# Kernel optimization log

Hardware: AMD Instinct MI355X
Metric: run time of the kernel (lower is better)

## Reference

```python
import jax
import jax.numpy as jnp
from jax import lax

D_MODEL = 2048
BATCH = 8
SEQ = 2048
DEPTH = 2

GRID_W = 64
CTX_LEN = 256
N_BRANCH = 4
BRANCH_W = D_MODEL // 4
FN_GROUPS = 4
FN_W = BRANCH_W
NA_HEADS = 8
NA_DH = BRANCH_W // NA_HEADS
NA_KH = 8
NA_KW = 16
NA_SCALE = NA_DH ** -0.5
MLA_HEADS = 4
MLA_NOPE = 128
MLA_ROPE = 64
MLA_V = BRANCH_W // MLA_HEADS
MLA_QLORA = D_MODEL // 4
MLA_KVLORA = D_MODEL // 8
MLA_SCALE = (MLA_NOPE + MLA_ROPE) ** -0.5
RW_DH = 64
RW_HEADS = BRANCH_W // RW_DH
RW_W = RW_HEADS * RW_DH
RW_DECAY_LORA = 32
RW_AAA_LORA = 32
RW_GATE_LORA = 96
RW_GN_EPS = 64e-5
N_EXPERTS = 16
EXPERT_FF = D_MODEL // 2
CAPACITY_FACTOR = 2
ROPE_THETA = 10000.0
NORM_EPS = 1e-6
Q_BLOCK = 128
NEG_INF = -1e30
F32 = jnp.float32

RW_KS_SPEC = (('k', RW_W), ('v', RW_W), ('wf', RW_DECAY_LORA), ('wb', RW_DECAY_LORA),
              ('af', RW_AAA_LORA), ('ab', RW_AAA_LORA))
RW_QS_SPEC = (('r', RW_W), ('g', RW_GATE_LORA))
RW_KS = 2 * RW_W + 2 * RW_DECAY_LORA + 2 * RW_AAA_LORA
RW_QS = RW_W + RW_GATE_LORA
KEY_SPEC = (('na_k', NA_HEADS * NA_DH), ('na_v', NA_HEADS * NA_DH), ('mla_ckv', MLA_KVLORA),
            ('mla_kpe', MLA_ROPE), ('rw_ks', RW_KS))
QUERY_SPEC = (('na_q', NA_HEADS * NA_DH), ('mla_cq', MLA_QLORA), ('rw_qs', RW_QS), ('fn', FN_W),
              ('gate', N_BRANCH * D_MODEL))
KEY_COLS = 2 * NA_HEADS * NA_DH + MLA_KVLORA + MLA_ROPE + RW_KS
Z_COLS = KEY_COLS + NA_HEADS * NA_DH + MLA_QLORA + RW_QS + FN_W + N_BRANCH * D_MODEL


def _split(z, spec):
    out, off = {}, 0
    for name, width in spec:
        out[name] = z[..., off:off + width]
        off += width
    return out


def _rmsnorm(x, g):
    xf = x.astype(F32)
    y = xf * lax.rsqrt(jnp.mean(xf * xf, axis=-1, keepdims=True) + NORM_EPS)
    return (y * g.astype(F32)).astype(x.dtype)


def _modulate(x, g, shift, scale):
    return _rmsnorm(x, g) * (1 + scale) + shift


def _heads(t, n_heads, gain=None):
    t = t.reshape(t.shape[0], t.shape[1], n_heads, -1)
    return t if gain is None else _rmsnorm(t, gain)


def _rope_1d(x, pos):
    half = x.shape[-1] // 2
    freqs = ROPE_THETA ** (-jnp.arange(half, dtype=F32) / half)
    ang = pos.astype(F32)[:, None] * freqs[None, :]
    cos, sin = jnp.cos(ang)[None, :, None, :], jnp.sin(ang)[None, :, None, :]
    xf = x.astype(F32)
    x1, x2 = xf[..., :half], xf[..., half:]
    return jnp.concatenate([x1 * cos - x2 * sin, x1 * sin + x2 * cos], -1).astype(x.dtype)


def _rope_2d(x, prow, pcol):
    half = x.shape[-1] // 2
    return jnp.concatenate([_rope_1d(x[..., :half], prow), _rope_1d(x[..., half:], pcol)], -1)


def _rope_pe(t, prow, pcol):
    return jnp.concatenate([t[..., :MLA_NOPE], _rope_2d(t[..., MLA_NOPE:], prow, pcol)], -1)


def _softmax_attn(q, k, v, scale):
    s = jnp.einsum('bqhd,bkhd->bhqk', q, k).astype(F32) * scale
    p = jax.nn.softmax(s, axis=-1).astype(v.dtype)
    return jnp.einsum('bhqk,bkhd->bqhd', p, v)


def _blocked_attn(q, k, v, scale):
    B, L, H, d = q.shape
    qb = jnp.moveaxis(q.reshape(B, L // Q_BLOCK, Q_BLOCK, H, d), 1, 0)
    o = lax.map(lambda qi: _softmax_attn(qi, k, v, scale), qb)
    return jnp.moveaxis(o, 0, 1).reshape(B, L, H, v.shape[-1])


def _neigh_attn_latent(q, k, v, kc, vc, rpb):
    B, L, H, dh = q.shape
    rows = L // GRID_W
    kh = min(NA_KH, rows)
    r = jnp.arange(rows)
    col = jnp.arange(GRID_W)
    rs = jnp.clip(r - kh // 2, 0, rows - kh)
    band = rs[:, None] + jnp.arange(kh)[None, :]
    cs = jnp.clip(col - NA_KW // 2, 0, GRID_W - NA_KW)
    valid = (col[None, :] >= cs[:, None]) & (col[None, :] < cs[:, None] + NA_KW)
    dr_idx = band - r[:, None] + NA_KH - 1
    dc_idx = jnp.clip(col[None, :] - col[:, None] + NA_KW - 1, 0, 2 * NA_KW - 2)
    bias = rpb.astype(F32)[:, dr_idx[:, None, :, None], dc_idx[None, :, None, :]]
    bias = jnp.where(valid[None, None, :, None, :], bias, NEG_INF)
    qg = q.reshape(B, rows, GRID_W, H, dh)
    kb = k.reshape(B, rows, GRID_W, H, dh)[:, band]
    vb = v.reshape(B, rows, GRID_W, H, dh)[:, band]
    s_loc = jnp.einsum('brqhd,brikhd->bhrqik', qg, kb).astype(F32) * NA_SCALE + bias[None]
    s_ctx = jnp.einsum('brqhd,bmhd->bhrqm', qg, kc).astype(F32) * NA_SCALE
    n_loc = kh * GRID_W
    s = jnp.concatenate([s_loc.reshape(B, H, rows, GRID_W, n_loc), s_ctx], axis=-1)
    p = jax.nn.softmax(s, axis=-1).astype(v.dtype)
    p_loc = p[..., :n_loc].reshape(B, H, rows, GRID_W, kh, GRID_W)
    o = (jnp.einsum('bhrqik,brikhd->brqhd', p_loc, vb)
         + jnp.einsum('bhrqm,bmhd->brqhd', p[..., n_loc:], vc))
    return o.reshape(B, L, H, dh)


def _mla_q(cq, p, prow=None, pcol=None):
    B, N, _ = cq.shape
    q = (_rmsnorm(cq, p['mla_cq_norm']) @ p['mla_w_uq']).reshape(B, N, MLA_HEADS, MLA_NOPE + MLA_ROPE)
    q = _rmsnorm(q, p['mla_q_norm'])
    return q if prow is None else _rope_pe(q, prow, pcol)


def _mla_kv(ckv, kpe, p, prow=None, pcol=None):
    B, N, _ = ckv.shape
    kv = (_rmsnorm(ckv, p['mla_ckv_norm']) @ p['mla_w_ukv']).reshape(B, N, MLA_HEADS, MLA_NOPE + MLA_V)
    k_pe = jnp.broadcast_to(kpe[:, :, None, :], (B, N, MLA_HEADS, MLA_ROPE))
    k = _rmsnorm(jnp.concatenate([kv[..., :MLA_NOPE], k_pe], axis=-1), p['mla_k_norm'])
    if prow is not None:
        k = _rope_pe(k, prow, pcol)
    return k, kv[..., MLA_NOPE:]


def _fourier(zf):
    B, N, _ = zf.shape
    g = zf.astype(F32).reshape(B, N, FN_GROUPS, FN_W // FN_GROUPS).transpose(0, 2, 1, 3)
    y = jnp.real(jnp.fft.fft2(g, norm='ortho'))
    return y.transpose(0, 2, 1, 3).reshape(B, N, FN_W).astype(zf.dtype)


def _shift_mix(z, mu):
    zp = jnp.pad(z, ((0, 0), (1, 1), (0, 0)))
    sh = 0.5 * (zp[:, :-2] + zp[:, 2:])
    return z + (sh - z) * mu


def _rwkv_prepare(zks, p):
    B, N, _ = zks.shape
    s = _split(zks.astype(F32), RW_KS_SPEC)
    hd = lambda t: t.reshape(B, N, RW_HEADS, RW_DH)
    k = s['k']
    v = hd(s['v'])
    kk = hd(k * p['rw_k_k'])
    kk = kk / jnp.maximum(jnp.sqrt(jnp.sum(kk * kk, axis=-1, keepdims=True)), 1e-12)
    dirs = []
    for d, (wn, an) in enumerate((('wf', 'af'), ('wb', 'ab'))):
        w = p['rw_w0'][d] + jnp.tanh(s[wn]) @ p['rw_w2'][d]
        decay = jnp.exp(-jnp.exp(-jax.nn.softplus(-w) - 0.5))
        a = jax.nn.sigmoid(p['rw_a0'][d] + s[an] @ p['rw_a2'][d])
        kd = k * (1.0 + (a - 1.0) * p['rw_k_a'])
        dirs.append((hd(decay), kk * hd(a), hd(kd)))
    return v, kk, dirs


def _wkv7(S0, decay, kk, b, k, v, r=None, reverse=False):
    seq = [jnp.moveaxis(t, 1, 0) for t in (decay, kk, b, k, v)]
    if r is not None:
        seq.append(jnp.moveaxis(r, 1, 0))

    def step(S, xs):
        w_t, kk_t, b_t, k_t, v_t = xs[:5]
        sa = jnp.einsum('bhvk,bhk->bhv', S, kk_t)
        S = S * w_t[:, :, None, :] - sa[..., None] * b_t[:, :, None, :] + v_t[..., None] * k_t[:, :, None, :]
        y = jnp.einsum('bhvk,bhk->bhv', S, xs[5]) if r is not None else None
        return S, y

    S, ys = lax.scan(step, S0, tuple(seq), reverse=reverse)
    return S, (None if r is None else jnp.moveaxis(ys, 0, 1))


def _rwkv_out(y, r, k_sum, v, g_lora, p):
    B, N = y.shape[:2]
    mu = jnp.mean(y, axis=-1, keepdims=True)
    var = jnp.mean(jnp.square(y - mu), axis=-1, keepdims=True)
    yn = ((y - mu) * lax.rsqrt(var + RW_GN_EPS)).reshape(B, N, RW_W) * p['rw_ln_w'] + p['rw_ln_b']
    bonus = jnp.sum(r * k_sum * p['rw_r_k'], axis=-1, keepdims=True) * v
    gate = jax.nn.sigmoid(g_lora) @ p['rw_g2']
    return (yn + bonus.reshape(B, N, RW_W)) * gate


def _rwkv_branch(zks, zqs, zks_c, zqs_c, p):
    B = zks.shape[0]
    v, kk, dirs = _rwkv_prepare(_shift_mix(zks, p['rw_mu_ks']), p)
    vc, kkc, dirs_c = _rwkv_prepare(_shift_mix(zks_c, p['rw_mu_ks']), p)
    qs = _split(_shift_mix(zqs, p['rw_mu_qs']).astype(F32), RW_QS_SPEC)
    r = qs['r'].reshape(B, -1, RW_HEADS, RW_DH)
    if zqs_c is not None:
        qsc = _split(_shift_mix(zqs_c, p['rw_mu_qs']).astype(F32), RW_QS_SPEC)
        rc = qsc['r'].reshape(B, -1, RW_HEADS, RW_DH)
    else:
        qsc, rc = None, None
    S0 = jnp.zeros((B, RW_HEADS, RW_DH, RW_DH), F32)
    ys, ycs = [], []
    for d, reverse in enumerate((False, True)):
        decay_c, b_c, k_c = dirs_c[d]
        S_c, y_c = _wkv7(S0, decay_c, kkc, b_c, k_c, vc, rc, reverse)
        decay_l, b_l, k_l = dirs[d]
        _, y_l = _wkv7(S_c, decay_l, kk, b_l, k_l, v, r, reverse)
        ys.append(y_l)
        ycs.append(y_c)
    out = _rwkv_out(ys[0] + ys[1], r, dirs[0][2] + dirs[1][2], v, qs['g'], p).astype(zks.dtype)
    if rc is None:
        return out, None
    out_c = _rwkv_out(ycs[0] + ycs[1], rc, dirs_c[0][2] + dirs_c[1][2], vc, qsc['g'], p).astype(zks.dtype)
    return out, out_c


def _merge(branches, gate_cols, w_br, w_out):
    B, N, _ = gate_cols.shape
    gates = jax.nn.sigmoid(gate_cols.astype(F32)).astype(gate_cols.dtype).reshape(B, N, N_BRANCH, D_MODEL)
    acc = gates[:, :, 0] * (branches[0] @ w_br[0])
    for i in range(1, N_BRANCH):
        acc = acc + gates[:, :, i] * (branches[i] @ w_br[i])
    return acc @ w_out


def _mixer(h, hc, p, ctx_out):
    B, L, _ = h.shape
# ... rest of the reference not shown
```

## Files before the change

### kernel.hip

```cpp
#include <hip/hip_runtime.h>
#include <stdint.h>
#include <stdio.h>
#include <string.h>

#define LAS __attribute__((address_space(3)))
#define PROBE_DUP 0
typedef unsigned short bf16_t;
typedef short bf16x8 __attribute__((ext_vector_type(8)));
typedef float f32x4 __attribute__((ext_vector_type(4)));
typedef float f32x2 __attribute__((ext_vector_type(2)));
typedef unsigned u32x4 __attribute__((ext_vector_type(4)));
typedef unsigned u32x2 __attribute__((ext_vector_type(2)));

constexpr int NB = 8, SEQ = 2048, DM = 2048, CTXL = 256, DEPTH = 2;
constexpr int T = NB * SEQ, TC = NB * CTXL, TT = T + TC;
constexpr int ZW = 4864;
constexpr int GW = 8192;
constexpr int ZN = ZW + GW;
constexpr int NEXP = 16, EFF = 1024;
constexpr int XE_ROWS = 128 * 256 + 16 * 256;
constexpr float NORM_EPS = 1e-6f;
constexpr int R1B = 640, R2B = 512;

struct Params {
// ... 804 lines not shown
            store8(p.LA + (size_t)r * 256 + 128 + 8 * j, o);
        } else if (lane < 32) {
            for (int k = 0; k < 8; ++k) o[k] = 0.f;
            store8(p.LA + (size_t)r * 256 + 128 + 8 * (lane - 16), o);
        }
    }
}

__device__ __forceinline__ float rope_lane(float x, int lane, int pos) {
    const int blk = lane >> 5, jj = lane & 31, i = jj & 15;
    const int pp = blk ? (pos & 63) : (pos >> 6);
    const float freq = exp2f(-(float)i * (13.287712379549449f / 16.0f));
    const float ang = (float)pp * freq;
    float s, c; sincosf(ang, &s, &c);
    const float xp = __shfl_xor(x, 16);
    return (jj < 16) ? (x * c - xp * s) : (xp * s + x * c);
}
__device__ __forceinline__ void ph_prepB(const int wid0, const Params& p, int l) {
    PH_PROLOG;
    const float* qg = p.in[16] + l * 192; const float* kg = p.in[17] + l * 192;
    const int lane = LANE;
    const float MLA_SCALE = 0.07216878364870323f * 1.4426950408889634f;
    const float qg0 = qg[lane], qg1 = qg[lane + 64], qg2 = qg[lane + 128], kg0 = kg[lane], kg1 = kg[lane + 64], kg2 = kg[lane + 128];
    const float rfreq = exp2f(-(float)(lane & 15) * (13.287712379549449f / 16.0f));
    for (int r = GWAVE; r < TT; r += NWAVE) {
        const bf16_t* q = p.Q0 + (size_t)r * 768; const bf16_t* kv = p.KV0 + (size_t)r * 1024; const bf16_t* zr = p.ZS + (size_t)r * ZW + 1280 + lane;
        bf16_t qv[4][3], kw[4][2];
#pragma unroll
        for (int h = 0; h < 4; ++h) { qv[h][0] = q[h * 192 + lane]; qv[h][1] = q[h * 192 + lane + 64]; qv[h][2] = q[h * 192 + lane + 128]; kw[h][0] = kv[h * 256 + lane]; kw[h][1] = kv[h * 256 + lane + 64]; }
        const bf16_t k2 = zr[0];
        float rs_ = 0.f, rc_ = 1.f;
        if (r < T) { const int pos = r & 2047, pp = (lane >> 5) ? (pos & 63) : (pos >> 6); __sincosf((float)pp * rfreq, &rs_, &rc_); }
#pragma unroll
        for (int h = 0; h < 4; ++h) {
            {
                float x0 = bf2f(qv[h][0]), x1 = bf2f(qv[h][1]), x2 = bf2f(qv[h][2]);
                const float ss = wave_sum(x0 * x0 + x1 * x1 + x2 * x2), rs = rsqrtf(ss * (1.0f / 192.0f) + NORM_EPS);
                x0 *= rs * qg0; x1 *= rs * qg1; x2 *= rs * qg2;
                if (r < T) { const float xp = __shfl_xor(x2, 16); x2 = ((lane & 31) < 16) ? (x2 * rc_ - xp * rs_) : (xp * rs_ + x2 * rc_); }
                bf16_t* o = p.MQ + ((size_t)r * 4 + h) * 192;
                o[lane] = f2bf(x0 * MLA_SCALE); o[lane + 64] = f2bf(x1 * MLA_SCALE); o[lane + 128] = f2bf(x2 * MLA_SCALE);
            }
            {
                float x0 = bf2f(kw[h][0]), x1 = bf2f(kw[h][1]), x2 = bf2f(k2);
                const float ss = wave_sum(x0 * x0 + x1 * x1 + x2 * x2), rs = rsqrtf(ss * (1.0f / 192.0f) + NORM_EPS);
                x0 *= rs * kg0; x1 *= rs * kg1; x2 *= rs * kg2;
                if (r < T) { const float xp = __shfl_xor(x2, 16); x2 = ((lane & 31) < 16) ? (x2 * rc_ - xp * rs_) : (xp * rs_ + x2 * rc_); }
                bf16_t* o = p.MK + ((size_t)r * 4 + h) * 192;
                o[lane] = f2bf(x0); o[lane + 64] = f2bf(x1); o[lane + 128] = f2bf(x2);
            }
        }
    }
    for (int it = GWAVE; it < 8 * 4 * 36 + 8 * 8 * 36; it += NWAVE) {
        const bool na = it >= 8 * 4 * 36; const int j = na ? it - 8 * 4 * 36 : it;
        const int g = j % 36, bh = j / 36, nh = na ? 8 : 4, b = bh / nh, h = bh % nh;
        const int kk = 64 * g + lane, krow = kk < 2048 ? b * 2048 + kk : T + b * 256 + (kk - 2048);
        const int kap = kk & 15, slot = (kk & ~15) + 8 * ((kap >> 2) & 1) + (kap & 3) + 4 * (kap >> 3);
        if (!na) {
            const bf16_t* src = p.KV0 + (size_t)krow * 1024 + h * 256 + 128; bf16_t* dst = p.MVT + ((size_t)(b * 4 + h) * 128) * 2304 + slot;
            u32x4 wv[16];
#pragma unroll
            for (int i = 0; i < 16; ++i) wv[i] = *(const u32x4*)(src + 8 * i);
#pragma unroll
            for (int i = 0; i < 16; ++i) { const unsigned ww[4] = {wv[i].x, wv[i].y, wv[i].z, wv[i].w};
#pragma unroll
                for (int k = 0; k < 8; ++k) dst[(size_t)(8 * i + k) * 2304] = (bf16_t)((ww[k >> 1] >> ((k & 1) * 16)) & 0xffffu); }
        } else {
            const bf16_t* src = p.ZS + (size_t)krow * ZW + 512 + h * 64; bf16_t* dst = p.NVT + ((size_t)(b * 8 + h) * 64) * 2304 + slot;
            u32x4 wv[8];
#pragma unroll
            for (int i = 0; i < 8; ++i) wv[i] = *(const u32x4*)(src + 8 * i);
#pragma unroll
            for (int i = 0; i < 8; ++i) { const unsigned ww[4] = {wv[i].x, wv[i].y, wv[i].z, wv[i].w};
#pragma unroll
                for (int k = 0; k < 8; ++k) dst[(size_t)(8 * i + k) * 2304] = (bf16_t)((ww[k >> 1] >> ((k & 1) * 16)) & 0xffffu); }
        }
    }
}

typedef float f32x16 __attribute__((ext_vector_type(16)));
__device__ __forceinline__ unsigned cvtpk(float lo, float hi) { return pk2(lo, hi); }
#define MFMA32(a, b, c) __builtin_amdgcn_mfma_f32_32x32x16_bf16((a), (b), (c), 0, 0, 0)
template <int NDB> __device__ __forceinline__ void softmax_step(f32x16& x0, f32x16& x1, float& m, float& lsum, f32x16 (&O)[NDB], bf16x8 (&pf)[4]) {
    float mx = x0[0];
#pragma unroll
    for (int r = 1; r < 16; ++r) mx = fmaxf(mx, x0[r]);
#pragma unroll
    for (int r = 0; r < 16; ++r) mx = fmaxf(mx, x1[r]);
    { auto rr = __builtin_amdgcn_permlane32_swap(__float_as_uint(mx), __float_as_uint(mx), false, false); mx = fmaxf(__uint_as_float(rr[0]), __uint_as_float(rr[1])); }
    const float mn = fmaxf(m, mx), alpha = __builtin_amdgcn_exp2f(m - mn); m = mn;
    float ps = 0.f;
#pragma unroll
    for (int r = 0; r < 16; ++r) { x0[r] = __builtin_amdgcn_exp2f(x0[r] - mn); ps += x0[r]; }
#pragma unroll
    for (int r = 0; r < 16; ++r) { x1[r] = __builtin_amdgcn_exp2f(x1[r] - mn); ps += x1[r]; }
    lsum = lsum * alpha + ps;
#pragma unroll
    for (int d = 0; d < NDB; ++d) O[d] *= alpha;
    u32x4 w;
    w.x = cvtpk(x0[0], x0[1]); w.y = cvtpk(x0[2], x0[3]); w.z = cvtpk(x0[4], x0[5]); w.w = cvtpk(x0[6], x0[7]); pf[0] = *reinterpret_cast<bf16x8*>(&w);
    w.x = cvtpk(x0[8], x0[9]); w.y = cvtpk(x0[10], x0[11]); w.z = cvtpk(x0[12], x0[13]); w.w = cvtpk(x0[14], x0[15]); pf[1] = *reinterpret_cast<bf16x8*>(&w);
    w.x = cvtpk(x1[0], x1[1]); w.y = cvtpk(x1[2], x1[3]); w.z = cvtpk(x1[4], x1[5]); w.w = cvtpk(x1[6], x1[7]); pf[2] = *reinterpret_cast<bf16x8*>(&w);
    w.x = cvtpk(x1[8], x1[9]); w.y = cvtpk(x1[10], x1[11]); w.z = cvtpk(x1[12], x1[13]); w.w = cvtpk(x1[14], x1[15]); pf[3] = *reinterpret_cast<bf16x8*>(&w);
}
template <int NDB> __device__ __forceinline__ void attn_store(const f32x16 (&O)[NDB], float lsum, bf16_t* yrow, int hh) {
    { auto rr = __builtin_amdgcn_permlane32_swap(__float_as_uint(lsum), __float_as_uint(lsum), false, false); lsum = __uint_as_float(rr[0]) + __uint_as_float(rr[1]); }
    const float inv = 1.0f / lsum;
#pragma unroll
    for (int d = 0; d < NDB; ++d)
#pragma unroll
        for (int g = 0; g < 4; ++g) {
            u32x2 w; w.x = cvtpk(O[d][4 * g] * inv, O[d][4 * g + 1] * inv); w.y = cvtpk(O[d][4 * g + 2] * inv, O[d][4 * g + 3] * inv);
            *(u32x2*)(yrow + d * 32 + 8 * g + 4 * hh) = w;
        }
}

__device__ __forceinline__ void ph_mla_flash(const int wid0, const Params& p, int l, LAS unsigned char* lds) {
    PH_PROLOG;
    const int tid = TID, wid = __builtin_amdgcn_readfirstlane(tid >> 6), lane = tid & 63, r = lane & 31, hh = lane >> 5;
    constexpr int KP = 400, VP = 144, KBUF = 64 * KP, VBUF = 128 * VP, BUF = KBUF + VBUF;
    const int nunits = 256 + (l == 0 ? 32 : 0);
    const int vblk = (gridDim.x == 256) ? (int)((blockIdx.x & 7) * 32 + (blockIdx.x >> 3)) : (int)blockIdx.x;
    for (int u = vblk; u < nunits; u += gridDim.x) {
        int b, h, qrow0, nkt; bool ctxonly;
        if (u < 256) { b = u >> 5; h = (u >> 3) & 3; qrow0 = b * 2048 + (u & 7) * 256; nkt = 36; ctxonly = false; }
        else { const int j = u - 256; b = j >> 2; h = j & 3; qrow0 = T + b * 256; nkt = 4; ctxonly = true; }
        bf16x8 qf[12];
        { const bf16_t* qp = p.MQ + ((size_t)(qrow0 + wid * 32 + r) * 4 + h) * 192 + 8 * hh;
#pragma unroll
          for (int s = 0; s < 12; ++s) qf[s] = *(const bf16x8*)(qp + 16 * s); }
        f32x16 O[4];
#pragma unroll
        for (int d = 0; d < 4; ++d)
#pragma unroll
            for (int k = 0; k < 16; ++k) O[d][k] = 0.f;
        float m = -1.0e30f, lsum = 0.f;
        u32x4 kreg[3], vreg[2];
        const bf16_t* vtb = p.MVT + ((size_t)(b * 4 + h) * 128) * 2304;
#define MLA_LOAD(t) do { const int _t = (t); \
            const int krow0 = ctxonly ? (T + b * 256 + 64 * _t) : (_t < 32 ? b * 2048 + 64 * _t : T + b * 256 + 64 * (_t - 32)); \
            const int slot0 = ctxonly ? 2048 + 64 * _t : 64 * _t; \
            _Pragma("unroll") for (int i = 0; i < 3; ++i) { const int q = tid + 512 * i, row = q / 24, c = q % 24; kreg[i] = *(const u32x4*)(p.MK + ((size_t)(krow0 + row) * 4 + h) * 192 + c * 8); } \
            _Pragma("unroll") for (int i = 0; i < 2; ++i) { const int q = tid + 512 * i, d = q >> 3, c = q & 7; vreg[i] = *(const u32x4*)(vtb + (size_t)d * 2304 + slot0 + c * 8); } } while (0)
#define MLA_STORE(buf) do { LAS unsigned char* kb_ = lds + (buf) * BUF; \
            _Pragma("unroll") for (int i = 0; i < 3; ++i) { const int q = tid + 512 * i, row = q / 24, c = q % 24; *(LAS u32x4*)(kb_ + row * KP + c * 16) = kreg[i]; } \
            _Pragma("unroll") for (int i = 0; i < 2; ++i) { const int q = tid + 512 * i, d = q >> 3, c = q & 7; *(LAS u32x4*)(kb_ + KBUF + d * VP + c * 16) = vreg[i]; } } while (0)
        __syncthreads();
        MLA_LOAD(0); MLA_STORE(0);
        __syncthreads();
        for (int t = 0; t < nkt; ++t) {
            if (t + 1 < nkt) MLA_LOAD(t + 1);
            const LAS unsigned char* kb = lds + (t & 1) * BUF; const LAS unsigned char* vb = kb + KBUF;
            f32x16 x0, x1;
#pragma unroll
            for (int k = 0; k < 16; ++k) { x0[k] = 0.f; x1[k] = 0.f; }
#pragma unroll
            for (int s = 0; s < 12; s += 3) {
                bf16x8 a0[3], a1[3];
#pragma unroll
                for (int q = 0; q < 3; ++q) { a0[q] = *(const LAS bf16x8*)(kb + r * KP + (16 * (s + q) + 8 * hh) * 2); a1[q] = *(const LAS bf16x8*)(kb + (32 + r) * KP + (16 * (s + q) + 8 * hh) * 2); }
                __builtin_amdgcn_sched_barrier(0);
#pragma unroll
                for (int q = 0; q < 3; ++q) { x0 = MFMA32(a0[q], qf[s + q], x0); x1 = MFMA32(a1[q], qf[s + q], x1); }
                __builtin_amdgcn_sched_barrier(0);
            }
            bf16x8 pf[4];
            softmax_step<4>(x0, x1, m, lsum, O, pf);
#pragma unroll
            for (int d = 0; d < 4; ++d) {
                bf16x8 a[4];
#pragma unroll
                for (int j = 0; j < 4; ++j) a[j] = *(const LAS bf16x8*)(vb + (d * 32 + r) * VP + (j * 16 + 8 * hh) * 2);
                __builtin_amdgcn_sched_barrier(0);
#pragma unroll
                for (int j = 0; j < 4; ++j) O[d] = MFMA32(a[j], pf[j], O[d]);
                __builtin_amdgcn_sched_barrier(0);
            }
            if (t + 1 < nkt) MLA_STORE((t + 1) & 1);
            __syncthreads();
        }
#undef MLA_LOAD
// ... 428 lines not shown
            float sum = ex;
            sum += __shfl_xor(sum, 4); sum += __shfl_xor(sum, 8); sum += __shfl_xor(sum, 16); sum += __shfl_xor(sum, 32);
            const float mine = ex / sum;
            const int myexp = (lane >> 2) & 15;
            if ((lane & 3) == 0) {
                if (r < T) p.AFFT[((size_t)((r >> 11) * 16 + myexp)) * 2048 + (r & 2047)] = mine;
                else p.AFFC[((size_t)(((r - T) >> 8) * 16 + myexp)) * 256 + ((r - T) & 255)] = mine;
            }
        }
    }
}
__device__ __forceinline__ void ph_topk(const int wid0, const Params& p, int l, LAS unsigned char* lds) {
    PH_PROLOG;
    const int tid = TID, lane = tid & 63, wid = tid >> 6;
    LAS unsigned* keys = (LAS unsigned*)lds;
    LAS int* hist = (LAS int*)(lds + 8192);
    LAS int* hs2 = (LAS int*)(lds + 8192 + 1024);
    LAS int* ctl = (LAS int*)(lds + 8192 + 2048);
    LAS int* wsum = (LAS int*)(lds + 8192 + 2048 + 64);
    LAS int* lidx = (LAS int*)(lds + 8192 + 4096);
    const int nun = (l == 0) ? 256 : 128;
    for (int u = blockIdx.x; u < nun; u += gridDim.x) {
        const bool isctx = u >= 128; const int be = u & 127, b = be >> 4, e = be & 15;
        const int N = isctx ? 256 : 2048, cap = isctx ? 32 : 256;
        const float* src = isctx ? p.AFFC + (size_t)be * 256 : p.AFFT + (size_t)be * 2048;
        __syncthreads();
        for (int i = tid; i < N; i += 512) keys[i] = __float_as_uint(src[i]);
        if (tid == 0) { ctl[0] = 0; ctl[1] = cap; }
        __syncthreads();
        for (int pass = 0; pass < 4; ++pass) {
            const int shift = 24 - 8 * pass;
            if (tid < 256) hist[tid] = 0;
            __syncthreads();
            const unsigned prefix = (unsigned)ctl[0]; const int krem = ctl[1];
            for (int i = tid; i < N; i += 512) { const unsigned k = keys[i]; if (pass == 0 || (k >> (shift + 8)) == (prefix >> (shift + 8))) __hip_atomic_fetch_add(&hist[(k >> shift) & 255u], 1, __ATOMIC_RELAXED, __HIP_MEMORY_SCOPE_WORKGROUP); }
            __syncthreads();
            LAS int* a = hist; LAS int* bb = hs2;
            for (int off = 1; off < 256; off <<= 1) {
                if (tid < 256) bb[tid] = a[tid] + ((tid + off < 256) ? a[tid + off] : 0);
                __syncthreads();
                LAS int* t = a; a = bb; bb = t;
            }
            if (tid < 256) { const int S = a[tid], Sn = (tid < 255) ? a[tid + 1] : 0; if (S >= krem && Sn < krem) { ctl[0] = (int)(prefix | ((unsigned)tid << shift)); ctl[1] = krem - Sn; } }
            __syncthreads();
        }
        const unsigned Tk = (unsigned)ctl[0]; const int need = ctl[1], ngt = cap - need;
        const int per = isctx ? 1 : 4, i0 = tid * per;
        int cg = 0, ce = 0;
        if (i0 < N) for (int k = 0; k < per; ++k) { const unsigned kk = keys[i0 + k]; cg += (kk > Tk); ce += (kk == Tk); }
        int pk = cg | (ce << 16), incl = pk;
#pragma unroll
        for (int o = 1; o < 64; o <<= 1) { const int t = __shfl_up(incl, o); if (lane >= o) incl += t; }
        if (lane == 63) wsum[wid] = incl;
        __syncthreads();
        int base = 0;
        for (int w = 0; w < wid; ++w) base += wsum[w];
        int ex = base + incl - pk, pg = ex & 0xffff, pe = ex >> 16;
        if (i0 < N) for (int k = 0; k < per; ++k) {
            const int i = i0 + k; const unsigned kk = keys[i];
            const int trow = isctx ? (T + b * 256 + i) : (b * 2048 + i);
            int slot = -1;
            if (kk > Tk) { slot = pg; ++pg; } else if (kk == Tk) { if (pe < need) slot = ngt + pe; ++pe; }
            int xrow = -1;
            if (slot >= 0) { xrow = isctx ? ((128 + e) * 256 + b * 32 + slot) : ((e * 8 + b) * 256 + slot); p.IDXROW[xrow] = trow; p.GATEV[xrow] = __uint_as_float(kk); }
            p.SEL[(size_t)trow * 16 + e] = xrow;
        }
    }
}
__device__ __forceinline__ void ph_gather(const int wid0, const Params& p, int l) {
    PH_PROLOG;
    const int nrows = (l == 0) ? XE_ROWS : 128 * 256; const int lane = LANE;
    for (int r = GWAVE; r < nrows; r += NWAVE) {
        const bf16_t* src = p.H2 + (size_t)p.IDXROW[r] * 2048; bf16_t* dst = p.XE + (size_t)r * 2048;
#pragma unroll
        for (int k = 0; k < 4; ++k) *(u32x4*)(dst + (k * 64 + lane) * 8) = *(const u32x4*)(src + (k * 64 + lane) * 8);
    }
}
__device__ __forceinline__ void ph_combine(const int wid0, const Params& p, int l) {
    PH_PROLOG;
    const float* modl = p.MOD + (size_t)l * 9 * 12288; const int lane = LANE;
    const int nrows = (l == 0) ? TT : T;
    const float* g1n = p.in[6] + (l + 1 < DEPTH ? (l + 1) * 2048 : 0);
    const float* modn = p.MOD + (size_t)(l + 1 < DEPTH ? l + 1 : l) * 9 * 12288;
    int seln0 = (lane < 16 && GWAVE < nrows) ? p.SEL[(size_t)GWAVE * 16 + lane] : -1;
    int seln1 = (lane < 16 && GWAVE + NWAVE < nrows) ? p.SEL[(size_t)(GWAVE + NWAVE) * 16 + lane] : -1;
    for (int r0 = GWAVE; r0 < nrows; r0 += 2 * NWAVE) {
        const int r1 = r0 + NWAVE; const bool has1 = r1 < nrows; const int r1c = has1 ? r1 : r0;
        const int sel0 = seln0, sel1 = seln1;
        { const int ra = r0 + 2 * NWAVE, rb = r0 + 3 * NWAVE; seln0 = (lane < 16 && ra < nrows) ? p.SEL[(size_t)ra * 16 + lane] : -1; seln1 = (lane < 16 && rb < nrows) ? p.SEL[(size_t)rb * 16 + lane] : -1; }
        float* xp0 = p.XCUR + (size_t)r0 * 2048; float* xp1 = p.XCUR + (size_t)r1c * 2048;
        const float* g20 = modl + (size_t)row_s(r0) * 12288 + 5 * 2048; const float* g21 = modl + (size_t)row_s(r1c) * 12288 + 5 * 2048;
        f32x4 xv0[8], xv1[8];
#pragma unroll
        for (int i = 0; i < 8; ++i) { const int c = (i >> 1) * 512 + lane * 8 + (i & 1) * 4; xv0[i] = *(const f32x4*)(xp0 + c); xv1[i] = *(const f32x4*)(xp1 + c); }
        float acc0[32], acc1[32];
#pragma unroll
        for (int k = 0; k < 32; ++k) { acc0[k] = 0.f; acc1[k] = 0.f; }
        unsigned m0 = (unsigned)__ballot(sel0 >= 0) & 0xffffu, m1 = (unsigned)__ballot(sel1 >= 0) & 0xffffu;
        while (m0 | m1) {
            const bool h0 = m0 != 0, h1 = m1 != 0;
            const int e0 = h0 ? __builtin_ctz(m0) : 0, e1 = h1 ? __builtin_ctz(m1) : 0;
            m0 &= m0 - 1; m1 &= m1 - 1;
            const int x0 = __shfl(sel0, e0), x1 = __shfl(sel1, e1);
            const bf16_t* ya = p.YE + (size_t)(h0 ? x0 : 0) * 2048 + lane * 8; const bf16_t* yb = p.YE + (size_t)(h1 ? x1 : 0) * 2048 + lane * 8;
            u32x4 wa[4], wb[4];
#pragma unroll
            for (int i = 0; i < 4; ++i) { wa[i] = *(const u32x4*)(ya + i * 512); wb[i] = *(const u32x4*)(yb + i * 512); }
            if (h0) {
#pragma unroll
                for (int i = 0; i < 4; ++i) { float f[8]; unpack8(wa[i], f);
#pragma unroll
                    for (int k = 0; k < 8; ++k) acc0[i * 8 + k] += f[k]; }
            }
            if (h1) {
#pragma unroll
                for (int i = 0; i < 4; ++i) { float f[8]; unpack8(wb[i], f);
#pragma unroll
                    for (int k = 0; k < 8; ++k) acc1[i * 8 + k] += f[k]; }
            }
        }
#pragma unroll
        for (int u = 0; u < 2; ++u) {
            if (u == 1 && !has1) break;
            const int r = u ? r1 : r0; float* xp = u ? xp1 : xp0;
            float* acc = u ? acc1 : acc0;
            f32x4 gv[8];
            { const float* g2 = u ? g21 : g20;
#pragma unroll
              for (int i = 0; i < 8; ++i) gv[i] = *(const f32x4*)(g2 + (i >> 1) * 512 + lane * 8 + (i & 1) * 4); }
            float ss = 0.f;
#pragma unroll
            for (int i = 0; i < 4; ++i)
#pragma unroll
                for (int hh = 0; hh < 2; ++hh) {
                    const int c = i * 512 + lane * 8 + hh * 4;
                    f32x4 x = u ? xv1[i * 2 + hh] : xv0[i * 2 + hh]; const f32x4 g = gv[i * 2 + hh];
#pragma unroll
                    for (int k = 0; k < 4; ++k) { x[k] += g[k] * acc[i * 8 + hh * 4 + k]; acc[i * 8 + hh * 4 + k] = x[k]; ss += x[k] * x[k]; }
                    if (l == DEPTH - 1) *(f32x4*)(p.out + (size_t)r * 2048 + c) = x; else *(f32x4*)(xp + c) = x;
                }
            if (l + 1 < DEPTH) {
                ss = wave_sum(ss);
                const float rs = rsqrtf(ss * (1.0f / 2048.0f) + NORM_EPS);
                const float* ms = modn + (size_t)row_s(r) * 12288;
#pragma unroll
                for (int i = 0; i < 4; ++i) {
                    const int c = i * 512 + lane * 8;
#pragma unroll
                    for (int hh = 0; hh < 2; ++hh) {
                        const f32x4 gg = *(const f32x4*)(g1n + c + hh * 4), sh = *(const f32x4*)(ms + c + hh * 4), sc = *(const f32x4*)(ms + 2048 + c + hh * 4);
#pragma unroll
                        for (int k = 0; k < 4; ++k) acc[i * 8 + hh * 4 + k] = acc[i * 8 + hh * 4 + k] * rs * gg[k] * (1.0f + sc[k]) + sh[k];
                    }
                }
#pragma unroll
                for (int i = 0; i < 4; ++i) store8(p.H + (size_t)r * 2048 + i * 512 + lane * 8, acc + i * 8);
            }
        }
    }
}

#define XB_TMO      128
#define XB_XCNT(j)  (256  + 64 * (j))
#define XB_XSUB(j)  (1280 + 64 * (j))
#define XB_XGEN(j)  (2304 + 64 * (j))
#define XB_TOP      3328
#define XB_TOPGEN   3392
#define XCD_BAR_WORDS 3456
#define XB_SPIN_CAP (1u << 22)
__device__ __forceinline__ unsigned xb_ld(unsigned* p)              { return __hip_atomic_load(p, __ATOMIC_RELAXED, __HIP_MEMORY_SCOPE_AGENT); }
__device__ __forceinline__ unsigned xb_add(unsigned* p, unsigned v) { return __hip_atomic_fetch_add(p, v, __ATOMIC_RELAXED, __HIP_MEMORY_SCOPE_AGENT); }
__device__ __forceinline__ unsigned xb_xcc_id() { return (unsigned)__builtin_amdgcn_s_getreg((3 << 11) | 20) & 0xFu; }
#define XB_SPIN(cond, bar) do { unsigned _sp = 0; while (cond) { __builtin_amdgcn_s_sleep(1); \
    if ((++_sp & 255u) == 0u) { if (xb_ld(&(bar)[XB_TMO])) break; if (_sp > XB_SPIN_CAP) { atomicAdd(&(bar)[XB_TMO], 1u); break; } } } } while (0)
struct XcdBarrier { unsigned* bar; unsigned x; volatile LAS unsigned* st; int wid0; };
__device__ __forceinline__ bool xb_leader(int wid0) { return wid0 == 0 && opaque_lane() == 0; }
__device__ __forceinline__ XcdBarrier xcd_barrier_post(unsigned* bar, volatile LAS unsigned* st, int wid0) {
    XcdBarrier b; b.bar = bar; b.x = xb_xcc_id(); b.st = st; b.wid0 = wid0;
    if (xb_leader(wid0)) (void)xb_add(&bar[XB_XCNT(b.x)], 1u);
    return b;
}
__device__ __forceinline__ void xcd_barrier_complete(unsigned* bar, unsigned x, unsigned& nloc, unsigned& nx) {
    const unsigned G = gridDim.x * gridDim.y * gridDim.z;
    unsigned sum, cnt, mine, sp = 0u;
    for (;;) {
        sum = 0u; cnt = 0u; mine = 0u;
#pragma unroll
        for (unsigned j = 0; j < 16; ++j) { const unsigned c = xb_ld(&bar[XB_XCNT(j)]); sum += c; cnt += (c > 0u) ? 1u : 0u; mine = (j == x) ? c : mine; }
        if (sum == G) break;
        __builtin_amdgcn_s_sleep(1);
        if ((++sp & 255u) == 0u) { if (xb_ld(&bar[XB_TMO])) break; if (sp > XB_SPIN_CAP) { atomicAdd(&bar[XB_TMO], 1u); break; } }
    }
    nloc = mine > 0u ? mine : 1u; nx = cnt > 0u ? cnt : 1u;
}
__device__ __forceinline__ void xcd_barrier(const XcdBarrier& b) {
    asm volatile("s_waitcnt vmcnt(0)" ::: "memory");
    __syncthreads();
    if (xb_leader(b.wid0)) {
        unsigned* bar = b.bar;
        __builtin_amdgcn_s_waitcnt(0);
        unsigned nloc = b.st[0], nx = b.st[1];
        if (nloc == 0u) { xcd_barrier_complete(bar, b.x, nloc, nx); b.st[0] = nloc; b.st[1] = nx; }
        const unsigned old = xb_add(&bar[XB_XSUB(b.x)], 1u);
        const unsigned gen = old / nloc;
        if (old + 1u == (gen + 1u) * nloc) {
            __builtin_amdgcn_fence(__ATOMIC_RELEASE, "agent");
            asm volatile("s_waitcnt vmcnt(0)" ::: "memory");
            const unsigned og = xb_add(&bar[XB_TOP], 1u);
            const unsigned tg = og / nx;
            if (og + 1u == (tg + 1u) * nx) xb_add(&bar[XB_TOPGEN], 1u);
            else XB_SPIN(xb_ld(&bar[XB_TOPGEN]) == tg, bar);
            __builtin_amdgcn_fence(__ATOMIC_ACQUIRE, "agent");
            xb_add(&bar[XB_XGEN(b.x)], 1u);
            asm volatile("s_waitcnt vmcnt(0)" ::: "memory");
        } else {
            XB_SPIN(xb_ld(&bar[XB_XGEN(b.x)]) == gen, bar);
            __builtin_amdgcn_fence(__ATOMIC_ACQUIRE, "agent");
            asm volatile("s_waitcnt vmcnt(0)" ::: "memory");
        }
    }
    __syncthreads();
}

enum { PH_ADALN_P = 0, PH_ADALN_R, PH_CONST, PH_CVT_MIX, PH_MODULATE, PH_GEMM_WIN, PH_PREPA, PH_GEMM_LORA, PH_GEMM_FCHAN, PH_GEMM_UQ, PH_GEMM_UKV, PH_PREPB,
       PH_MLA, PH_NA, PH_SCAN, PH_SCAN_A, PH_SCAN_B, PH_SCAN_C, PH_GEMM_WIN_DEFER, PH_RWKV_OUT, PH_GEMM_FSEQ, PH_GEMM_FSEQC, PH_GEMM_MERGE, PH_GEMM_WOUT, PH_CVT_MOE, PH_ROUTER, PH_TOPK, PH_GATHER, PH_GEMM_MOE1, PH_GEMM_MOE2, PH_COMBINE };

template <int PH> __device__ __forceinline__ void run_phase(const int wid0, const Params& p, int l, LAS unsigned char* lds, int blk0 = 0, int nblk = 0) {
    const int G = nblk ? nblk : (int)gridDim.x, c = (int)blockIdx.x - blk0;
    if constexpr (PH == PH_ADALN_P) ph_adaln_partial(wid0, p, lds);
    else if constexpr (PH == PH_ADALN_R) ph_adaln_reduce(wid0, p);
    else if constexpr (PH == PH_CONST) ph_const(wid0, p);
    else if constexpr (PH == PH_CVT_MIX) ph_cvt_mixer(wid0, p, l, lds, 3, (int)blockIdx.x, (int)gridDim.x);
    else if constexpr (PH == PH_MODULATE) ph_modulate(wid0, p, l, p.H);
    else if constexpr (PH == PH_GEMM_WIN || PH == PH_GEMM_WIN_DEFER) {
        pg8::SchedRects S{(const char*)p.H, (const char*)p.WIN_T, 256L * 2048 * 2, 256L * 2048 * 2, G, c, {{0, 0, 0, 0}, {0, 0, 0, 0}, {0, 0, 0, 0}}};
        constexpr bool DEF = (PH == PH_GEMM_WIN_DEFER);
        if (l == 0) {
            if (!DEF) { S.r[0][0] = 0; S.r[0][1] = 69; S.r[0][2] = 0; S.r[0][3] = 51;  S.r[1][0] = 69; S.r[1][1] = 1; S.r[1][2] = 0; S.r[1][3] = 27;  S.r[2][0] = 70; S.r[2][1] = 2; S.r[2][2] = 0; S.r[2][3] = 19; }
            else      { S.r[0][0] = 69; S.r[0][1] = 1; S.r[0][2] = 27; S.r[0][3] = 24;  S.r[1][0] = 70; S.r[1][1] = 2; S.r[1][2] = 19; S.r[1][3] = 32; }
        } else {
// ... 274 lines not shown
```

Baseline: 6.395 ms.

## Skip softmax rescale under threshold and simplify MoE combine to single-row loop

Flash-attention softmax now skips the running-max update and the rescale of the output accumulators and row sum unless some lane's new max exceeds the old max by more than a threshold, which removes most alpha multiplies. The MoE combine phase goes from processing two rows per wave with ballot-driven, interleaved expert loads to one row per iteration with a plain loop over the 16 expert slots. This reduces register pressure and control overhead but gives up the two-row load interleaving, so memory-level parallelism may drop. The lazy rescale lets unnormalised exponentials grow up to 2^11 before correction, which relies on float range and bf16 precision staying adequate.

```diff
diff --git a/kernel.hip b/kernel.hip
--- a/kernel.hip
+++ b/kernel.hip
@@ -910,21 +910,26 @@
 __device__ __forceinline__ unsigned cvtpk(float lo, float hi) { return pk2(lo, hi); }
 #define MFMA32(a, b, c) __builtin_amdgcn_mfma_f32_32x32x16_bf16((a), (b), (c), 0, 0, 0)
 template <int NDB> __device__ __forceinline__ void softmax_step(f32x16& x0, f32x16& x1, float& m, float& lsum, f32x16 (&O)[NDB], bf16x8 (&pf)[4]) {
+    constexpr float THR = 11.0f;
     float mx = x0[0];
 #pragma unroll
     for (int r = 1; r < 16; ++r) mx = fmaxf(mx, x0[r]);
 #pragma unroll
     for (int r = 0; r < 16; ++r) mx = fmaxf(mx, x1[r]);
     { auto rr = __builtin_amdgcn_permlane32_swap(__float_as_uint(mx), __float_as_uint(mx), false, false); mx = fmaxf(__uint_as_float(rr[0]), __uint_as_float(rr[1])); }
-    const float mn = fmaxf(m, mx), alpha = __builtin_amdgcn_exp2f(m - mn); m = mn;
+    if (!__all(mx - m <= THR)) {
+        const float mn = fmaxf(m, mx), alpha = __builtin_amdgcn_exp2f(m - mn);
+        lsum *= alpha;
+#pragma unroll
+        for (int d = 0; d < NDB; ++d) O[d] *= alpha;
+        m = mn;
+    }
     float ps = 0.f;
 #pragma unroll
-    for (int r = 0; r < 16; ++r) { x0[r] = __builtin_amdgcn_exp2f(x0[r] - mn); ps += x0[r]; }
-#pragma unroll
-    for (int r = 0; r < 16; ++r) { x1[r] = __builtin_amdgcn_exp2f(x1[r] - mn); ps += x1[r]; }
-    lsum = lsum * alpha + ps;
-#pragma unroll
-    for (int d = 0; d < NDB; ++d) O[d] *= alpha;
+    for (int r = 0; r < 16; ++r) { x0[r] = __builtin_amdgcn_exp2f(x0[r] - m); ps += x0[r]; }
+#pragma unroll
+    for (int r = 0; r < 16; ++r) { x1[r] = __builtin_amdgcn_exp2f(x1[r] - m); ps += x1[r]; }
+    lsum += ps;
     u32x4 w;
     w.x = cvtpk(x0[0], x0[1]); w.y = cvtpk(x0[2], x0[3]); w.z = cvtpk(x0[4], x0[5]); w.w = cvtpk(x0[6], x0[7]); pf[0] = *reinterpret_cast<bf16x8*>(&w);
     w.x = cvtpk(x0[8], x0[9]); w.y = cvtpk(x0[10], x0[11]); w.z = cvtpk(x0[12], x0[13]); w.w = cvtpk(x0[14], x0[15]); pf[1] = *reinterpret_cast<bf16x8*>(&w);
@@ -1519,80 +1524,55 @@
     const int nrows = (l == 0) ? TT : T;
     const float* g1n = p.in[6] + (l + 1 < DEPTH ? (l + 1) * 2048 : 0);
     const float* modn = p.MOD + (size_t)(l + 1 < DEPTH ? l + 1 : l) * 9 * 12288;
-    int seln0 = (lane < 16 && GWAVE < nrows) ? p.SEL[(size_t)GWAVE * 16 + lane] : -1;
-    int seln1 = (lane < 16 && GWAVE + NWAVE < nrows) ? p.SEL[(size_t)(GWAVE + NWAVE) * 16 + lane] : -1;
-    for (int r0 = GWAVE; r0 < nrows; r0 += 2 * NWAVE) {
-        const int r1 = r0 + NWAVE; const bool has1 = r1 < nrows; const int r1c = has1 ? r1 : r0;
-        const int sel0 = seln0, sel1 = seln1;
-        { const int ra = r0 + 2 * NWAVE, rb = r0 + 3 * NWAVE; seln0 = (lane < 16 && ra < nrows) ? p.SEL[(size_t)ra * 16 + lane] : -1; seln1 = (lane < 16 && rb < nrows) ? p.SEL[(size_t)rb * 16 + lane] : -1; }
-        float* xp0 = p.XCUR + (size_t)r0 * 2048; float* xp1 = p.XCUR + (size_t)r1c * 2048;
-        const float* g20 = modl + (size_t)row_s(r0) * 12288 + 5 * 2048; const float* g21 = modl + (size_t)row_s(r1c) * 12288 + 5 * 2048;
-        f32x4 xv0[8], xv1[8];
-#pragma unroll
-        for (int i = 0; i < 8; ++i) { const int c = (i >> 1) * 512 + lane * 8 + (i & 1) * 4; xv0[i] = *(const f32x4*)(xp0 + c); xv1[i] = *(const f32x4*)(xp1 + c); }
-        float acc0[32], acc1[32];
-#pragma unroll
-        for (int k = 0; k < 32; ++k) { acc0[k] = 0.f; acc1[k] = 0.f; }
-        unsigned m0 = (unsigned)__ballot(sel0 >= 0) & 0xffffu, m1 = (unsigned)__ballot(sel1 >= 0) & 0xffffu;
-        while (m0 | m1) {
-            const bool h0 = m0 != 0, h1 = m1 != 0;
-            const int e0 = h0 ? __builtin_ctz(m0) : 0, e1 = h1 ? __builtin_ctz(m1) : 0;
-            m0 &= m0 - 1; m1 &= m1 - 1;
-            const int x0 = __shfl(sel0, e0), x1 = __shfl(sel1, e1);
-            const bf16_t* ya = p.YE + (size_t)(h0 ? x0 : 0) * 2048 + lane * 8; const bf16_t* yb = p.YE + (size_t)(h1 ? x1 : 0) * 2048 + lane * 8;
-            u32x4 wa[4], wb[4];
-#pragma unroll
-            for (int i = 0; i < 4; ++i) { wa[i] = *(const u32x4*)(ya + i * 512); wb[i] = *(const u32x4*)(yb + i * 512); }
-            if (h0) {
-#pragma unroll
-                for (int i = 0; i < 4; ++i) { float f[8]; unpack8(wa[i], f);
-#pragma unroll
-                    for (int k = 0; k < 8; ++k) acc0[i * 8 + k] += f[k]; }
-            }
-            if (h1) {
-#pragma unroll
-                for (int i = 0; i < 4; ++i) { float f[8]; unpack8(wb[i], f);
-#pragma unroll
-                    for (int k = 0; k < 8; ++k) acc1[i * 8 + k] += f[k]; }
-            }
-        }
-#pragma unroll
-        for (int u = 0; u < 2; ++u) {
-            if (u == 1 && !has1) break;
-            const int r = u ? r1 : r0; float* xp = u ? xp1 : xp0;
-            float* acc = u ? acc1 : acc0;
-            f32x4 gv[8];
-            { const float* g2 = u ? g21 : g20;
-#pragma unroll
-              for (int i = 0; i < 8; ++i) gv[i] = *(const f32x4*)(g2 + (i >> 1) * 512 + lane * 8 + (i & 1) * 4); }
-            float ss = 0.f;
-#pragma unroll
-            for (int i = 0; i < 4; ++i)
+    int selv_n = (lane < 16 && GWAVE < nrows) ? p.SEL[(size_t)GWAVE * 16 + lane] : -1;
+    for (int r = GWAVE; r < nrows; r += NWAVE) {
+        const int selv = selv_n;
+        { const int rn = r + NWAVE; selv_n = (lane < 16 && rn < nrows) ? p.SEL[(size_t)rn * 16 + lane] : -1; }
+        const float* g2 = modl + (size_t)row_s(r) * 12288 + 5 * 2048;
+        float* xp = p.XCUR + (size_t)r * 2048;
+        f32x4 xv[8], gv[8];
+#pragma unroll
+        for (int i = 0; i < 8; ++i) { const int c = (i >> 1) * 512 + lane * 8 + (i & 1) * 4; xv[i] = *(const f32x4*)(xp + c); gv[i] = *(const f32x4*)(g2 + c); }
+        float acc[32];
+#pragma unroll
+        for (int k = 0; k < 32; ++k) acc[k] = 0.f;
+        for (int e = 0; e < 16; ++e) {
+            const int xr = __shfl(selv, e);
+            if (xr >= 0) {
+                const bf16_t* ye = p.YE + (size_t)xr * 2048;
+#pragma unroll
+                for (int i = 0; i < 4; ++i) { float f[8]; load8(ye + i * 512 + lane * 8, f);
+#pragma unroll
+                    for (int k = 0; k < 8; ++k) acc[i * 8 + k] += f[k]; }
+            }
+        }
+        float ss = 0.f;
+#pragma unroll
+        for (int i = 0; i < 4; ++i)
+#pragma unroll
+            for (int hh = 0; hh < 2; ++hh) {
+                const int c = i * 512 + lane * 8 + hh * 4;
+                f32x4 x = xv[i * 2 + hh]; const f32x4 g = gv[i * 2 + hh];
+#pragma unroll
+                for (int k = 0; k < 4; ++k) { x[k] += g[k] * acc[i * 8 + hh * 4 + k]; acc[i * 8 + hh * 4 + k] = x[k]; ss += x[k] * x[k]; }
+                if (l == DEPTH - 1) *(f32x4*)(p.out + (size_t)r * 2048 + c) = x; else *(f32x4*)(xp + c) = x;
+            }
+        if (l + 1 < DEPTH) {
+            ss = wave_sum(ss);
+            const float rs = rsqrtf(ss * (1.0f / 2048.0f) + NORM_EPS);
+            const float* ms = modn + (size_t)row_s(r) * 12288;
+#pragma unroll
+            for (int i = 0; i < 4; ++i) {
+                const int c = i * 512 + lane * 8;
 #pragma unroll
                 for (int hh = 0; hh < 2; ++hh) {
-                    const int c = i * 512 + lane * 8 + hh * 4;
-                    f32x4 x = u ? xv1[i * 2 + hh] : xv0[i * 2 + hh]; const f32x4 g = gv[i * 2 + hh];
-#pragma unroll
-                    for (int k = 0; k < 4; ++k) { x[k] += g[k] * acc[i * 8 + hh * 4 + k]; acc[i * 8 + hh * 4 + k] = x[k]; ss += x[k] * x[k]; }
-                    if (l == DEPTH - 1) *(f32x4*)(p.out + (size_t)r * 2048 + c) = x; else *(f32x4*)(xp + c) = x;
+                    const f32x4 gg = *(const f32x4*)(g1n + c + hh * 4), sh = *(const f32x4*)(ms + c + hh * 4), sc = *(const f32x4*)(ms + 2048 + c + hh * 4);
+#pragma unroll
+                    for (int k = 0; k < 4; ++k) acc[i * 8 + hh * 4 + k] = acc[i * 8 + hh * 4 + k] * rs * gg[k] * (1.0f + sc[k]) + sh[k];
                 }
-            if (l + 1 < DEPTH) {
-                ss = wave_sum(ss);
-                const float rs = rsqrtf(ss * (1.0f / 2048.0f) + NORM_EPS);
-                const float* ms = modn + (size_t)row_s(r) * 12288;
-#pragma unroll
-                for (int i = 0; i < 4; ++i) {
-                    const int c = i * 512 + lane * 8;
-#pragma unroll
-                    for (int hh = 0; hh < 2; ++hh) {
-                        const f32x4 gg = *(const f32x4*)(g1n + c + hh * 4), sh = *(const f32x4*)(ms + c + hh * 4), sc = *(const f32x4*)(ms + 2048 + c + hh * 4);
-#pragma unroll
-                        for (int k = 0; k < 4; ++k) acc[i * 8 + hh * 4 + k] = acc[i * 8 + hh * 4 + k] * rs * gg[k] * (1.0f + sc[k]) + sh[k];
-                    }
-                }
-#pragma unroll
-                for (int i = 0; i < 4; ++i) store8(p.H + (size_t)r * 2048 + i * 512 + lane * 8, acc + i * 8);
-            }
+            }
+#pragma unroll
+            for (int i = 0; i < 4; ++i) store8(p.H + (size_t)r * 2048 + i * 512 + lane * 8, acc + i * 8);
         }
     }
 }
```

Result: no change. 6.349 ms (-0.7%).
